# Kernel tuning notes

Measured on AMD Instinct MI355X. Metric: run time of the kernel, lower is better.

Reference implementation:

```python
"""Hybrid decoder trunk: DEPTH layers, each with a gated parallel token-mixing sub-layer and a squared-ReLU MLP sub-layer.

Inputs:
  x         (BATCH, SEQ, D_MODEL) float32   residual stream
  mem       (BATCH, MEM_LEN, D_MODEL) float32  fixed memory tokens
  positions (BATCH, SEQ) int32              absolute token positions (rotary)
  + per-layer learned parameters stacked on a leading DEPTH axis.
Output: (BATCH, SEQ, D_MODEL) residual stream after DEPTH layers.

Per layer:
  h = RMSNorm(x)
  [q/k/v diff | MLA q-latent | MLA kv-latent + rope key | cross q | gate logits] = h @ W_in
  y_diff = DiffAttn(...) @ W_diff_o      (causal differential attention, 8 heads)
  y_mla  = MLA(...)      @ W_mla_o       (causal multi-head latent attention, 8 heads)
  y_mem  = CrossAttn(mem)@ W_cross_o     (4 heads into 256 memory tokens)
  x = x + (sig(g_diff)*y_diff + sig(g_mla)*y_mla + sig(g_mem)*y_mem) @ W_out
  x = x + relu(RMSNorm(x) @ W1)^2 @ W2
"""
import math
import jax, jax.numpy as jnp
from jax import lax
import numpy as np

D_MODEL = 1024
BATCH = 32
SEQ = 2048
DEPTH = 4

MEM_LEN = 256
ROPE_THETA = 10000.0
EPS = 1e-6
Q_BLOCK = 128
MAX_POS_OFFSET = 4096

DIFF_HEADS = 8
DIFF_HEAD_DIM = 64
DIFF_V_DIM = 2 * DIFF_HEAD_DIM
DIFF_QK_W = DIFF_HEADS * 2 * DIFF_HEAD_DIM
DIFF_V_W = DIFF_HEADS * DIFF_V_DIM

MLA_HEADS = 8
MLA_Q_LORA = 384
MLA_KV_LORA = 256
MLA_NOPE_DIM = 64
MLA_ROPE_DIM = 32
MLA_V_DIM = 64
MLA_QK_DIM = MLA_NOPE_DIM + MLA_ROPE_DIM
MLA_V_W = MLA_HEADS * MLA_V_DIM

CROSS_HEADS = 4
CROSS_HEAD_DIM = 128
CROSS_W = CROSS_HEADS * CROSS_HEAD_DIM

N_BRANCHES = 3
D_FF = 4 * D_MODEL

IN_SIZES = (DIFF_QK_W, DIFF_QK_W, DIFF_V_W, MLA_Q_LORA, MLA_KV_LORA + MLA_ROPE_DIM, CROSS_W, N_BRANCHES * D_MODEL)
IN_WIDTH = sum(IN_SIZES)


def rmsnorm(x, gain):
    xf = x.astype(jnp.float32)
    y = xf * lax.rsqrt(jnp.mean(xf * xf, axis=-1, keepdims=True) + EPS)
    return (y * gain.astype(jnp.float32)).astype(x.dtype)


def rotary_tables(positions, dim):
    inv_freq = ROPE_THETA ** (-jnp.arange(0, dim, 2, dtype=jnp.float32) / dim)
    ang = positions.astype(jnp.float32)[..., None] * inv_freq
    return jnp.cos(ang), jnp.sin(ang)


def rotary(x, cos, sin):
    xf = x.astype(jnp.float32)
    x1, x2 = jnp.split(xf, 2, axis=-1)
    return jnp.concatenate([x1 * cos - x2 * sin, x2 * cos + x1 * sin], axis=-1).astype(x.dtype)


def causal_block_attention(q, k, v, scale):
    """q,k: (B,S,H,M,Dk) with M softmax maps per head; v: (B,S,H,Dv).
    Returns (B,S,H,M,Dv): for each map m, softmax_causal(q_m k_m^T) v.
    Queries are swept in blocks of Q_BLOCK rows."""
    B, S, H, M, Dk = q.shape
    nb = S // Q_BLOCK
    qb = q.reshape(B, nb, Q_BLOCK, H, M, Dk).transpose(1, 0, 2, 3, 4, 5)
    key_pos = jnp.arange(S)

    def one_block(args):
        q_blk, blk = args
        s = jnp.einsum('bqhmd,bkhmd->bhmqk', q_blk, k).astype(jnp.float32) * scale
        q_pos = blk * Q_BLOCK + jnp.arange(Q_BLOCK)
        mask = key_pos[None, :] <= q_pos[:, None]
        s = jnp.where(mask, s, -jnp.inf)
        p = jax.nn.softmax(s, axis=-1).astype(v.dtype)
        return jnp.einsum('bhmqk,bkhd->bqhmd', p, v)

    out = lax.map(one_block, (qb, jnp.arange(nb)))
    return out.transpose(1, 0, 2, 3, 4, 5).reshape(B, S, H, M, v.shape[-1])


def diff_attention(q, k, v, q_gain, k_gain, lam_vecs, out_gain, cos, sin, layer_idx):
    B, S, _ = q.shape
    q = q.reshape(B, S, DIFF_HEADS, 2, DIFF_HEAD_DIM)
    k = k.reshape(B, S, DIFF_HEADS, 2, DIFF_HEAD_DIM)
    v = v.reshape(B, S, DIFF_HEADS, DIFF_V_DIM)
    c, s_ = cos[:, :, None, None, :], sin[:, :, None, None, :]
    q = rotary(rmsnorm(q, q_gain), c, s_)
    k = rotary(rmsnorm(k, k_gain), c, s_)
    o = causal_block_attention(q, k, v, DIFF_HEAD_DIM ** -0.5)
    lam_init = 0.8 - 0.6 * math.exp(-0.3 * layer_idx)
    lv = lam_vecs.astype(jnp.float32)
    lam = jnp.exp(jnp.sum(lv[0] * lv[1])) - jnp.exp(jnp.sum(lv[2] * lv[3])) + lam_init
    o = o[:, :, :, 0, :] - lam.astype(o.dtype) * o[:, :, :, 1, :]
    o = rmsnorm(o, out_gain) * (1.0 - lam_init)
    return o.reshape(B, S, DIFF_V_W)


def latent_attention(c_q, c_kv_kr, qa_gain, w_qb, kva_gain, w_kvb, q_gain, k_gain, cos, sin):
    B, S, _ = c_q.shape
    q = (rmsnorm(c_q, qa_gain) @ w_qb).reshape(B, S, MLA_HEADS, MLA_QK_DIM)
    q_nope, q_rope = jnp.split(q, [MLA_NOPE_DIM], axis=-1)
    q_rope = rotary(q_rope, cos[:, :, None, :], sin[:, :, None, :])
    c_kv, k_rope = jnp.split(c_kv_kr, [MLA_KV_LORA], axis=-1)
    kv = (rmsnorm(c_kv, kva_gain) @ w_kvb).reshape(B, S, MLA_HEADS, MLA_NOPE_DIM + MLA_V_DIM)
    k_nope, v = jnp.split(kv, [MLA_NOPE_DIM], axis=-1)
    k_rope = rotary(k_rope, cos, sin)
    k_rope = jnp.broadcast_to(k_rope[:, :, None, :], (B, S, MLA_HEADS, MLA_ROPE_DIM))
    q = rmsnorm(jnp.concatenate([q_nope, q_rope], axis=-1), q_gain)
    k = rmsnorm(jnp.concatenate([k_nope, k_rope], axis=-1), k_gain)
    o = causal_block_attention(q[:, :, :, None, :], k[:, :, :, None, :], v, MLA_QK_DIM ** -0.5)
    return o.reshape(B, S, MLA_V_W)


def memory_cross_attention(q, mem_n, w_mem_kv, q_gain, k_gain):
    B, S, _ = q.shape
    q = rmsnorm(q.reshape(B, S, CROSS_HEADS, CROSS_HEAD_DIM), q_gain)
    kv = (mem_n @ w_mem_kv).reshape(B, mem_n.shape[1], 2, CROSS_HEADS, CROSS_HEAD_DIM)
    k = rmsnorm(kv[:, :, 0], k_gain)
    v = kv[:, :, 1]
    s = jnp.einsum('bshd,bmhd->bhsm', q, k).astype(jnp.float32) * (CROSS_HEAD_DIM ** -0.5)
    p = jax.nn.softmax(s, axis=-1).astype(v.dtype)
    o = jnp.einsum('bhsm,bmhd->bshd', p, v)
    return o.reshape(B, S, CROSS_W)


def setup_inputs(seed: int = 0) -> dict:
    key = jax.random.key(seed)
    ks = iter(jax.random.split(key, 40))
    L = DEPTH

    def nrm(shape, fan_in, scale=1.0):
        return jax.random.normal(next(ks), shape, jnp.float32) * (scale * fan_in ** -0.5)

    def gain(shape):
        return 1.0 + 0.02 * jax.random.normal(next(ks), shape, jnp.float32)

    res_scale = (2 * DEPTH) ** -0.5
    x = jax.random.normal(next(ks), (BATCH, SEQ, D_MODEL), jnp.float32)
    mem = jax.random.normal(next(ks), (BATCH, MEM_LEN, D_MODEL), jnp.float32)
    offset = jax.random.randint(next(ks), (BATCH, 1), 0, MAX_POS_OFFSET, dtype=jnp.int32)
    positions = (offset + jnp.arange(SEQ, dtype=jnp.int32)[None, :]).astype(jnp.int32)
    return {
        "x": x,
        "mem": mem,
        "positions": positions,
        "g_mix": gain((L, D_MODEL)),
        "w_in": nrm((L, D_MODEL, IN_WIDTH), D_MODEL),
        "b_gate": 0.01 * jax.random.normal(next(ks), (L, N_BRANCHES * D_MODEL), jnp.float32),
        "diff_q_gain": gain((L, DIFF_HEAD_DIM)),
        "diff_k_gain": gain((L, DIFF_HEAD_DIM)),
        "diff_lambda": 0.1 * jax.random.normal(next(ks), (L, 4, DIFF_HEAD_DIM), jnp.float32),
        "diff_out_gain": gain((L, DIFF_V_DIM)),
        "w_diff_o": nrm((L, DIFF_V_W, D_MODEL), DIFF_V_W),
        "mla_qa_gain": gain((L, MLA_Q_LORA)),
        "w_mla_qb": nrm((L, MLA_Q_LORA, MLA_HEADS * MLA_QK_DIM), MLA_Q_LORA),
        "mla_kva_gain": gain((L, MLA_KV_LORA)),
        "w_mla_kvb": nrm((L, MLA_KV_LORA, MLA_HEADS * (MLA_NOPE_DIM + MLA_V_DIM)), MLA_KV_LORA),
        "mla_q_gain": gain((L, MLA_QK_DIM)),
        "mla_k_gain": gain((L, MLA_QK_DIM)),
        "w_mla_o": nrm((L, MLA_V_W, D_MODEL), MLA_V_W),
        "mem_gain": gain((L, D_MODEL)),
        "w_mem_kv": nrm((L, D_MODEL, 2 * CROSS_W), D_MODEL),
        "cross_q_gain": gain((L, CROSS_HEAD_DIM)),
        "cross_k_gain": gain((L, CROSS_HEAD_DIM)),
        "w_cross_o": nrm((L, CROSS_W, D_MODEL), CROSS_W),
        "w_out": nrm((L, D_MODEL, D_MODEL), D_MODEL, res_scale),
        "g_mlp": gain((L, D_MODEL)),
        "w_mlp1": nrm((L, D_MODEL, D_FF), D_MODEL),
        "w_mlp2": nrm((L, D_FF, D_MODEL), D_FF, res_scale),
    }


def reference(x, mem, positions, g_mix, w_in, b_gate, diff_q_gain, diff_k_gain, diff_lambda,
              diff_out_gain, w_diff_o, mla_qa_gain, w_mla_qb, mla_kva_gain, w_mla_kvb,
              mla_q_gain, mla_k_gain, w_mla_o, mem_gain, w_mem_kv, cross_q_gain, cross_k_gain,
              w_cross_o, w_out, g_mlp, w_mlp1, w_mlp2):
    B, S, D = x.shape
    cos_d, sin_d = rotary_tables(positions, DIFF_HEAD_DIM)
    cos_r, sin_r = rotary_tables(positions, MLA_ROPE_DIM)
    split_idx = np.cumsum(IN_SIZES)[:-1].tolist()

    for l in range(DEPTH):
        h = rmsnorm(x, g_mix[l])
        dq, dk, dv, c_q, c_kv_kr, xq, gate_logits = jnp.split(h @ w_in[l], split_idx, axis=-1)

        y_diff = diff_attention(dq, dk, dv, diff_q_gain[l], diff_k_gain[l], diff_lambda[l],
                                diff_out_gain[l], cos_d, sin_d, l) @ w_diff_o[l]
        y_mla = latent_attention(c_q, c_kv_kr, mla_qa_gain[l], w_mla_qb[l], mla_kva_gain[l],
                                 w_mla_kvb[l], mla_q_gain[l], mla_k_gain[l], cos_r, sin_r) @ w_mla_o[l]
        mem_n = rmsnorm(mem, mem_gain[l])
        y_mem = memory_cross_attention(xq, mem_n, w_mem_kv[l], cross_q_gain[l], cross_k_gain[l]) @ w_cross_o[l]

        gates = jax.nn.sigmoid((gate_logits + b_gate[l]).reshape(B, S, N_BRANCHES, D))
        merged = gates[:, :, 0] * y_diff + gates[:, :, 1] * y_mla + gates[:, :, 2] * y_mem
        x = x + merged @ w_out[l]

        u = rmsnorm(x, g_mlp[l]) @ w_mlp1[l]
        x = x + jnp.square(jax.nn.relu(u)) @ w_mlp2[l]
    return x
```

## Files before the change

### kernel.hip

```cpp
#include <hip/hip_runtime.h>
#include <hip/hip_cooperative_groups.h>
#include <stdint.h>
#include <stdio.h>
#define NO_D 1
namespace cg = cooperative_groups;

typedef unsigned short bf16_t;
using bf16x8 = __attribute__((ext_vector_type(8))) short;
using f32x16 = __attribute__((ext_vector_type(16))) float;
typedef unsigned u4 __attribute__((ext_vector_type(4)));
typedef unsigned u2 __attribute__((ext_vector_type(2)));
typedef float f4 __attribute__((ext_vector_type(4)));
#define DI __device__ __forceinline__
#define MFMA(a, b, c) __builtin_amdgcn_mfma_f32_32x32x16_bf16((a), (b), (c), 0, 0, 0)

constexpr int T = 65536, DM = 1024, NB = 32, SEQ = 2048, NL = 4, MEML = 256, MEMR = NB * MEML;
constexpr int NTHR = 512;
constexpr int DUP_K = -1;
constexpr float EPSV = 1e-6f;
constexpr int WIN_N = 7424;
constexpr int WIN_GATE0 = 4352;

constexpr size_t MiB = 1024ull * 1024ull;
constexpr size_t OFF_XB = 0;
// ... 24 lines not shown
constexpr size_t W_MO = W_DO + 1024 * 1024;
constexpr size_t W_CO = W_MO + 1024 * 768;
constexpr size_t W_OUT = W_CO + 1024 * 512;
constexpr size_t W_1 = W_OUT + 1024 * 1024;
constexpr size_t W_2 = W_1 + 4096 * 1024;
constexpr size_t W_END = W_2 + 4096 * 1024;
constexpr size_t WS_NEED = OFF_W + W_END * 2;

constexpr int LDS_ROW = 144;
constexpr int CS_LD = 132;
constexpr int CS_BYTES = 256 * CS_LD * 4;
constexpr int RS_OFF = 2 * 512 * LDS_ROW;
constexpr int LDS_BYTES = RS_OFF + 1024;

__constant__ float INVF64[32] = {1.000000000e+00f,7.498942614e-01f,5.623413324e-01f,4.216965139e-01f,3.162277639e-01f,2.371373773e-01f,1.778279394e-01f,1.333521307e-01f,1.000000015e-01f,7.498941571e-02f,5.623413250e-02f,4.216965288e-02f,3.162277490e-02f,2.371373773e-02f,1.778279431e-02f,1.333521493e-02f,9.999999776e-03f,7.498941850e-03f,5.623413250e-03f,4.216964822e-03f,3.162277630e-03f,2.371373586e-03f,1.778279431e-03f,1.333521446e-03f,1.000000047e-03f,7.498942432e-04f,5.623413017e-04f,4.216965172e-04f,3.162277571e-04f,2.371373703e-04f,1.778279402e-04f,1.333521504e-04f};
__constant__ float INVF32[16] = {1.000000000e+00f,5.623413324e-01f,3.162277639e-01f,1.778279394e-01f,1.000000015e-01f,5.623413250e-02f,3.162277490e-02f,1.778279431e-02f,9.999999776e-03f,5.623413250e-03f,3.162277630e-03f,1.778279431e-03f,1.000000047e-03f,5.623413017e-04f,3.162277571e-04f,1.778279402e-04f};

struct Params {
  const float* in[27];
  float* out;
  char* ws;
  int ph_lo, ph_hi;
  int dupk, per;
};

typedef __bf16 bf2_t __attribute__((ext_vector_type(2)));
typedef float fl2_t __attribute__((ext_vector_type(2)));
DI unsigned pack2(float a, float b) { fl2_t f = {a, b}; bf2_t r = __builtin_convertvector(f, bf2_t); return __builtin_bit_cast(unsigned, r); }
DI u4 pack8(const float* v) { u4 u; u.x = pack2(v[0], v[1]); u.y = pack2(v[2], v[3]); u.z = pack2(v[4], v[5]); u.w = pack2(v[6], v[7]); return u; }
DI int ltid() { int t = threadIdx.x; asm volatile("" : "+v"(t)); return t; }
DI int crow(int i, int h) { return (i & 3) + 8 * (i >> 2) + 4 * h; }
DI void rot_cs(int pos, float invf, float& c, float& s) {
  const float ang = (float)pos * invf;
  double rev = (double)ang * 0.15915494309189535;
  rev -= floor(rev);
  const float rf = (float)rev;
  c = __builtin_amdgcn_cosf(rf);
  s = __builtin_amdgcn_sinf(rf);
}
DI void load8(const float* Cs, int r, int q, float* v) {
  const f4 a = *(const f4*)(Cs + r * CS_LD + q * 8);
  const f4 b = *(const f4*)(Cs + r * CS_LD + q * 8 + 4);
  v[0] = a.x; v[1] = a.y; v[2] = a.z; v[3] = a.w; v[4] = b.x; v[5] = b.y; v[6] = b.z; v[7] = b.w;
}

template <int MI, int NI, int WGN, bool FDB>
DI void gemm_mainloop(const bf16_t* __restrict__ A, int lda, const bf16_t* __restrict__ B, int ldb, int K, f32x16 (&acc)[MI][NI], char* smem) {
  constexpr int BM = (8 / WGN) * MI * 32, BN = WGN * NI * 32;
  constexpr int ASZ = BM * 64, STAGE = (BM + BN) * 64;
  constexpr int NGA = BM / 128, NGB = BN / 128, NLD = NGA + NGB;
  static_assert(4 * STAGE <= RS_OFF, "ring");
  const int tid = ltid(), lane = tid & 63, wave = tid >> 6, l31 = lane & 31, h = lane >> 5;
  const int wu = __builtin_amdgcn_readfirstlane(wave);
  const int wm = wave / WGN, wn = wave % WGN;
  const int lrow = lane >> 2, lchk = (lane & 3) ^ ((lane >> 4) & 3);
  const bf16_t* ga = A + (size_t)(wu * NGA * 16 + lrow) * lda + lchk * 8;
  const bf16_t* gb = B + (size_t)(wu * NGB * 16 + lrow) * ldb + lchk * 8;
#pragma unroll
  for (int mi = 0; mi < MI; ++mi)
#pragma unroll
    for (int ni = 0; ni < NI; ++ni)
#pragma unroll
      for (int i = 0; i < 16; ++i) acc[mi][ni][i] = 0.f;
  auto issue = [&](int j) {
    char* st = smem + (j & 3) * STAGE;
    const int k0 = j * 32;
#pragma unroll
    for (int i = 0; i < NGA; ++i)
      __builtin_amdgcn_global_load_lds((const unsigned*)(ga + (size_t)(i * 16) * lda + k0), (unsigned*)(st + (wu * NGA + i) * 1024), 16, 0, 0);
#pragma unroll
    for (int i = 0; i < NGB; ++i)
      __builtin_amdgcn_global_load_lds((const unsigned*)(gb + (size_t)(i * 16) * ldb + k0), (unsigned*)(st + ASZ + (wu * NGB + i) * 1024), 16, 0, 0);
  };
  asm volatile("s_waitcnt vmcnt(0)" ::: "memory");
  __syncthreads();
  const int nk = K >> 5;
  issue(0); issue(1); issue(2);
  const int sw = (l31 >> 2) & 3;
  const int oa = (wm * MI * 32 + l31) * 64, ob = ASZ + (wn * NI * 32 + l31) * 64;
  const int c0 = ((0 + h) ^ sw) * 16, c1 = ((2 + h) ^ sw) * 16;
#pragma unroll 1
  for (int j = 0; j < nk; ++j) {
    if (j + 2 < nk) asm volatile("s_waitcnt vmcnt(%0)" ::"n"(2 * NLD) : "memory");
    else if (j + 1 < nk) asm volatile("s_waitcnt vmcnt(%0)" ::"n"(NLD) : "memory");
    else asm volatile("s_waitcnt vmcnt(0)" ::: "memory");
    asm volatile("s_waitcnt lgkmcnt(0)" ::: "memory");
    __builtin_amdgcn_s_barrier();
    if (j + 3 < nk) issue(j + 3);
    const char* st = smem + (j & 3) * STAGE;
    const char* pa = st + oa;
    const char* pb = st + ob;
    bf16x8 fa0[MI], fb0[NI], fa1[MI], fb1[NI];
#pragma unroll
    for (int mi = 0; mi < MI; ++mi) fa0[mi] = *(const bf16x8*)(pa + mi * 2048 + c0);
#pragma unroll
    for (int ni = 0; ni < NI; ++ni) fb0[ni] = *(const bf16x8*)(pb + ni * 2048 + c0);
    if (FDB) {
#pragma unroll
      for (int mi = 0; mi < MI; ++mi) fa1[mi] = *(const bf16x8*)(pa + mi * 2048 + c1);
#pragma unroll
      for (int ni = 0; ni < NI; ++ni) fb1[ni] = *(const bf16x8*)(pb + ni * 2048 + c1);
    }
#pragma unroll
    for (int mi = 0; mi < MI; ++mi)
#pragma unroll
      for (int ni = 0; ni < NI; ++ni) acc[mi][ni] = MFMA(fa0[mi], fb0[ni], acc[mi][ni]);
    __builtin_amdgcn_sched_barrier(0);
    if (!FDB) {
#pragma unroll
      for (int mi = 0; mi < MI; ++mi) fa1[mi] = *(const bf16x8*)(pa + mi * 2048 + c1);
#pragma unroll
      for (int ni = 0; ni < NI; ++ni) fb1[ni] = *(const bf16x8*)(pb + ni * 2048 + c1);
    }
#pragma unroll
    for (int mi = 0; mi < MI; ++mi)
#pragma unroll
      for (int ni = 0; ni < NI; ++ni) acc[mi][ni] = MFMA(fa1[mi], fb1[ni], acc[mi][ni]);
    __builtin_amdgcn_sched_barrier(0);
  }
  asm volatile("s_waitcnt lgkmcnt(0)" ::: "memory");
  __builtin_amdgcn_s_barrier();
}

using f32x4v = __attribute__((ext_vector_type(4))) float;
DI int lds_byte8(int r, int c) {
  const int st = (r >> 4) * 2 + (c >> 5), rr = r & 15, cc = c & 31, ob = rr * 64 + cc * 2;
  return st * 1024 + (ob ^ (((ob >> 9) & 1) << 5));
}
DI void stage_rc8(int b, int& R, int& C) {
  const int st = b / 1024, sb = b % 1024, swz = sb ^ (((sb >> 9) & 1) << 5);
  R = (st >> 1) * 16 + swz / 64; C = (st & 1) * 32 + (swz % 64) / 2;
}
DI void gemm8p(const bf16_t* __restrict__ A, const bf16_t* __restrict__ Bt, int K, f32x4v (&acc)[2][2][4][2], char* smem) {
  constexpr int BK8 = 64, HALF8 = 128, HTB = HALF8 * BK8 * 2;
  const int tid = ltid(), wid = tid >> 6, lane = tid & 63, wr = wid >> 2, wc = wid & 3, fr = lane & 15, fq = lane >> 4;
  const int wu8 = __builtin_amdgcn_readfirstlane(wid);
  unsigned goff[2];
#pragma unroll
  for (int i_ = 0; i_ < 2; ++i_) { int r_, c_; stage_rc8(tid * 16 + i_ * 8192, r_, c_); goff[i_] = (unsigned)(r_ * K + c_); }
  const int lfrag = ((fr * 64 + fq * 16) ^ ((fr >> 3) << 5));
  const char* la = smem + wr * 8192 + lfrag;
  const char* lb = smem + 4 * HTB + wc * 4096 + lfrag;
#define SA8(b, h) ((b) * 2 + (h))
#define SB8(b, h) (4 + (b) * 2 + (h))
#define STAGE8(Q, BASE, br, kt) do { const bf16_t* sb_ = (BASE) + ((long)(br) * K + (long)(kt) * BK8); \
    _Pragma("unroll") for (int i_ = 0; i_ < 2; ++i_) \
      __builtin_amdgcn_global_load_lds((const unsigned*)(sb_ + goff[i_]), (unsigned*)(smem + (Q) * HTB + i_ * 8192 + wu8 * 1024), 16, 0, 0); } while (0)
#define LDA8(dst, b, h) _Pragma("unroll") for (int m = 0; m < 4; ++m) _Pragma("unroll") for (int k = 0; k < 2; ++k) \
    dst[m][k] = *(const bf16x8*)(la + ((b) * 2 + (h)) * HTB + (m * 2 + k) * 1024)
#define LDB8(dst, b, h) _Pragma("unroll") for (int n = 0; n < 2; ++n) _Pragma("unroll") for (int k = 0; k < 2; ++k) \
    dst[n][k] = *(const bf16x8*)(lb + ((b) * 2 + (h)) * HTB + (n * 2 + k) * 1024)
#define MMA8(ai, bj, At_, Bt_) do { __builtin_amdgcn_s_setprio(1); \
    _Pragma("unroll") for (int m = 0; m < 4; ++m) _Pragma("unroll") for (int n = 0; n < 2; ++n) _Pragma("unroll") for (int k = 0; k < 2; ++k) \
      acc[ai][bj][m][n] = __builtin_amdgcn_mfma_f32_16x16x32_bf16(At_[m][k], Bt_[n][k], acc[ai][bj][m][n], 0, 0, 0); \
    __builtin_amdgcn_s_setprio(0); } while (0)
#define WAIT_V8(n) asm volatile("s_waitcnt vmcnt(" #n ")" ::: "memory")
#define WAIT_L8(n) asm volatile("s_waitcnt lgkmcnt(" #n ")" ::: "memory")
#define BAR8 __builtin_amdgcn_s_barrier()
#define SCHED8 __builtin_amdgcn_sched_barrier(0)
#pragma unroll
  for (int a = 0; a < 2; ++a)
#pragma unroll
    for (int b = 0; b < 2; ++b)
#pragma unroll
      for (int m = 0; m < 4; ++m)
#pragma unroll
        for (int n = 0; n < 2; ++n) acc[a][b][m][n] = f32x4v{0.f, 0.f, 0.f, 0.f};
  bf16x8 At[4][2], B0[2][2], B1[2][2];
  const int nt = K / BK8;
  asm volatile("s_waitcnt vmcnt(0)" ::: "memory");
  __syncthreads();
  STAGE8(SB8(0, 0), Bt, 0, 0); STAGE8(SA8(0, 0), A, 0, 0);
  STAGE8(SB8(0, 1), Bt, HALF8, 0); STAGE8(SA8(0, 1), A, HALF8, 0);
  if (wr == 1) BAR8;
  WAIT_V8(4); BAR8;
  STAGE8(SB8(1, 0), Bt, 0, 1); STAGE8(SA8(1, 0), A, 0, 1); STAGE8(SB8(1, 1), Bt, HALF8, 1);
  WAIT_V8(6); BAR8;
#pragma unroll 1
  for (int t = 0; t < nt - 2; t += 2) {
    LDB8(B0, 0, 0); SCHED8; LDA8(At, 0, 0); STAGE8(SA8(1, 1), A, HALF8, t + 1);
    WAIT_L8(8); BAR8; WAIT_L8(0); MMA8(0, 0, At, B0); BAR8; SCHED8;
    LDB8(B1, 0, 1); STAGE8(SB8(0, 0), Bt, 0, t + 2);
    BAR8; WAIT_L8(0); MMA8(0, 1, At, B1); BAR8;
    LDA8(At, 0, 1); STAGE8(SA8(0, 0), A, 0, t + 2);
    BAR8; WAIT_L8(0); MMA8(1, 0, At, B0); BAR8; SCHED8;
    STAGE8(SB8(0, 1), Bt, HALF8, t + 2);
    WAIT_V8(6); BAR8; MMA8(1, 1, At, B1); BAR8;
    LDB8(B0, 1, 0); SCHED8; LDA8(At, 1, 0); STAGE8(SA8(0, 1), A, HALF8, t + 2);
    WAIT_L8(8); BAR8; WAIT_L8(0); MMA8(0, 0, At, B0); BAR8; SCHED8;
    LDB8(B1, 1, 1); STAGE8(SB8(1, 0), Bt, 0, t + 3);
    BAR8; WAIT_L8(0); MMA8(0, 1, At, B1); BAR8;
    LDA8(At, 1, 1); STAGE8(SA8(1, 0), A, 0, t + 3);
    BAR8; WAIT_L8(0); MMA8(1, 0, At, B0); BAR8; SCHED8;
    STAGE8(SB8(1, 1), Bt, HALF8, t + 3);
    WAIT_V8(6); BAR8; MMA8(1, 1, At, B1); BAR8;
  }
  { LDB8(B0, 0, 0); LDA8(At, 0, 0); STAGE8(SA8(1, 1), A, HALF8, nt - 1);
    BAR8; WAIT_L8(0); MMA8(0, 0, At, B0); BAR8;
    LDB8(B1, 0, 1); BAR8; WAIT_L8(0); MMA8(0, 1, At, B1); BAR8;
    LDA8(At, 0, 1); WAIT_V8(4); BAR8; WAIT_L8(0); MMA8(1, 0, At, B0); MMA8(1, 1, At, B1); BAR8; }
  { LDB8(B0, 1, 0); LDA8(At, 1, 0); WAIT_V8(2); BAR8; WAIT_L8(0); MMA8(0, 0, At, B0); BAR8;
    LDB8(B1, 1, 1); WAIT_V8(0); BAR8; WAIT_L8(0); MMA8(0, 1, At, B1); BAR8;
    LDA8(At, 1, 1); BAR8; WAIT_L8(0); MMA8(1, 0, At, B0); MMA8(1, 1, At, B1); BAR8; }
  if (wr == 0) BAR8;
  asm volatile("s_waitcnt lgkmcnt(0)" ::: "memory");
  BAR8;
#undef SA8
#undef SB8
#undef STAGE8
#undef LDA8
#undef LDB8
#undef MMA8
#undef WAIT_V8
#undef WAIT_L8
#undef BAR8
#undef SCHED8
}

DI void fill_rs(float* rs, const float* ssq, int nparts, int pstride, int row0, float invK) {
  const int t = ltid();
  if (t < 256) {
    float r = 1.f;
    if (ssq) {
      float s = 0.f;
      for (int p = 0; p < nparts; ++p) s += ssq[(size_t)p * pstride + row0 + t];
      r = rsqrtf(s * invK + EPSV);
    }
    rs[t] = r;
  }
}

enum { EP_HEADROT = 0, EP_VT, EP_PLAIN, EP_KROPE, EP_NORM128, EP_QB, EP_KVB, EP_RES, EP_MLP1, EP_YTMP, EP_GATE };

struct Tile {
  int epi, row0, cb;
  bf16_t* dst; int ldd;
  const float* gain;
  float* ssq_out;
  const float* xsrc;
  float oscale;
  const bf16_t* ysrc;
  int accum;
};

DI void map_regular(int it, int bid, int NCB, int& rb, int& CB) {
  const int xcd = bid & 7, slot = bid >> 3;
  const int c = xcd * NCB + it;
  const int cgrp = c >> 5, rgrp = c & 31;
  rb = rgrp * 8 + (slot >> 2);
  CB = cgrp * 4 + (slot & 3);
}

template <int DK, int DV, int NM, bool CAUSAL>
DI void attn_block(const bf16_t* __restrict__ Q, int ldq, const bf16_t* __restrict__ Kg, int ldk, const bf16_t* __restrict__ Vt, int ldv,
                   int nkt, int q0, bf16_t* O, int ldo, float sc, float lam, const float* og, float omul, char* smem) {
  constexpr int KW = NM * DK, KCHV = KW / 8;
  constexpr int KBYTES = 64 * 256, VBYTES = DV * 128, STAGE = KBYTES + VBYTES;
  constexpr int NVI = DV / 64;
  constexpr int NLD = 2 + NVI;
  static_assert(KCHV <= 16 && 4 * STAGE <= RS_OFF, "lds");
  constexpr int NKC16 = DK / 16, NDVB = DV / 32;
  const int tid = ltid(), lane = tid & 63, wave = tid >> 6, h = lane >> 5, l31 = lane & 31;
  const int wq = (NM == 2) ? (wave & 3) : wave;
  const int mymap = (NM == 2) ? (wave >> 2) : 0;
  const int q0w = q0 + wq * 32;

  bf16x8 qf[NKC16];
  {
    const bf16_t* qp = Q + (size_t)(wq * 32 + l31) * ldq + mymap * DK + h * 8;
#pragma unroll
    for (int kc = 0; kc < NKC16; ++kc) qf[kc] = *(const bf16x8*)(qp + kc * 16);
#pragma unroll
    for (int kc = 0; kc < NKC16; ++kc) asm volatile("" : "+v"(qf[kc]));
  }
  f32x16 o[NDVB];
#pragma unroll
  for (int d = 0; d < NDVB; ++d)
#pragma unroll
    for (int i = 0; i < 16; ++i) o[d][i] = 0.f;
  f32x16 lacc;
#pragma unroll
  for (int i = 0; i < 16; ++i) lacc[i] = 0.f;
  u4 onesu; onesu.x = onesu.y = onesu.z = onesu.w = 0x3F803F80u;
  const bf16x8 ones = __builtin_bit_cast(bf16x8, onesu);

  const int wu = __builtin_amdgcn_readfirstlane(wave);
  const int krow = lane >> 4, kslot = lane & 15;
  const int vrow = lane >> 3, vslot = lane & 7;
  auto issue = [&](int kt) {
    char* st = smem + (kt & 3) * STAGE;
#pragma unroll
    for (int i = 0; i < 2; ++i) {
      const int r = (wu * 2 + i) * 4 + krow;
      const int c = kslot ^ (r & 15);
      if (KCHV == 16 || c < KCHV)
        __builtin_amdgcn_global_load_lds((const unsigned*)(Kg + (size_t)(kt * 64 + r) * ldk + c * 8), (unsigned*)(st + (wu * 2 + i) * 1024), 16, 0, 0);
    }
#pragma unroll
    for (int i = 0; i < NVI; ++i) {
      const int d = (wu * NVI + i) * 8 + vrow;
      const int c = vslot ^ ((d >> 1) & 7);
      __builtin_amdgcn_global_load_lds((const unsigned*)(Vt + (size_t)d * ldv + kt * 64 + c * 8), (unsigned*)(st + KBYTES + (wu * NVI + i) * 1024), 16, 0, 0);
    }
  };
  asm volatile("s_waitcnt vmcnt(0)" ::: "memory");
  __syncthreads();
  if (0 < nkt) issue(0);
// ... 295 lines not shown
            const f4 a = *(const f4*)kr, b = *(const f4*)(kr + 4);
            v[0] = a.x; v[1] = a.y; v[2] = a.z; v[3] = a.w; v[4] = b.x; v[5] = b.y; v[6] = b.z; v[7] = b.w;
          } else {
#pragma unroll
            for (int e = 0; e < 8; ++e) v[e] = 0.f;
          }
        }
        float ss = 0.f;
#pragma unroll
        for (int e = 0; e < 8; ++e) ss += v[e] * v[e];
        ss += __shfl_xor(ss, 1); ss += __shfl_xor(ss, 2); ss += __shfl_xor(ss, 4); ss += __shfl_xor(ss, 8);
        const float rn = rsqrtf(ss * (1.f / 96) + EPSV);
        if (q < 12) {
#pragma unroll
          for (int e = 0; e < 8; ++e) v[e] *= rn * t.oscale * t.gain[q * 8 + e];
          *(u4*)(t.dst + (size_t)row * 768 + t.cb * 96 + q * 8) = pack8(v);
        }
      } break;
      case EP_RES: {
        const float* xs = t.xsrc + (size_t)row * 1024 + t.cb * 128 + q * 8;
        const f4 a = *(const f4*)xs, b = *(const f4*)(xs + 4);
        v[0] += a.x; v[1] += a.y; v[2] += a.z; v[3] += a.w; v[4] += b.x; v[5] += b.y; v[6] += b.z; v[7] += b.w;
        float ss = 0.f;
#pragma unroll
        for (int e = 0; e < 8; ++e) ss += v[e] * v[e];
        ss += __shfl_xor(ss, 1); ss += __shfl_xor(ss, 2); ss += __shfl_xor(ss, 4); ss += __shfl_xor(ss, 8);
        float* xo = p.out + (size_t)row * 1024 + t.cb * 128 + q * 8;
        *(f4*)xo = f4{v[0], v[1], v[2], v[3]};
        *(f4*)(xo + 4) = f4{v[4], v[5], v[6], v[7]};
        *(u4*)(t.dst + (size_t)row * 1024 + t.cb * 128 + q * 8) = pack8(v);
        if (q == 0) t.ssq_out[row] = ss;
      } break;
      case EP_YTMP: {
        *(u4*)(t.dst + (size_t)r * 256 + t.cb * 128 + q * 8) = pack8(v);
      } break;
      case EP_GATE: {
        const u4 yu = *(const u4*)(t.ysrc + (size_t)r * 256 + q * 8);
        const f4 ba = *(const f4*)(t.gain + q * 8), bb = *(const f4*)(t.gain + q * 8 + 4);
        bf16_t* mp_ = t.dst + (size_t)row * 1024 + t.cb * 128 + q * 8;
        u4 mu; mu.x = mu.y = mu.z = mu.w = 0u;
        if (t.accum) mu = *(const u4*)mp_;
        const float bs[8] = {ba.x, ba.y, ba.z, ba.w, bb.x, bb.y, bb.z, bb.w};
        const unsigned yw[4] = {yu.x, yu.y, yu.z, yu.w}, mw[4] = {mu.x, mu.y, mu.z, mu.w};
#pragma unroll
        for (int e = 0; e < 8; ++e) {
          const float g = 1.f / (1.f + __expf(-(v[e] + bs[e])));
          const float y = __uint_as_float((e & 1) ? (yw[e >> 1] & 0xffff0000u) : (yw[e >> 1] << 16));
          const float m = __uint_as_float((e & 1) ? (mw[e >> 1] & 0xffff0000u) : (mw[e >> 1] << 16));
          v[e] = m + g * y;
        }
        *(u4*)mp_ = pack8(v);
      } break;
      case EP_MLP1: {
#pragma unroll
        for (int e = 0; e < 8; ++e) { const float u = fmaxf(v[e], 0.f); v[e] = u * u; }
        *(u4*)(t.dst + (size_t)row * t.ldd + t.cb * 128 + q * 8) = pack8(v);
      } break;
      default: break;
    }
  }
  if (t.epi == EP_KVB) {
    bf16_t* VMT = (bf16_t*)(p.ws + OFF_VMT);
    const int c = tid >> 3, r8 = tid & 7;
    const int b = t.row0 >> 11, s0 = t.row0 & 2047;
    bf16_t* d = VMT + ((size_t)(b * 512 + t.cb * 64 + c)) * SEQ + s0 + r8 * 32;
#pragma unroll
    for (int j = 0; j < 4; ++j) {
      float v[8];
#pragma unroll
      for (int e = 0; e < 8; ++e) { const int r = r8 * 32 + j * 8 + e; v[e] = Cs[r * CS_LD + 64 + c] * rs[r]; }
      bf16_t* d16 = d + (j >> 1) * 16;
      u2 lo, hi; lo.x = pack2(v[0], v[1]); lo.y = pack2(v[2], v[3]); hi.x = pack2(v[4], v[5]); hi.y = pack2(v[6], v[7]);
      *(u2*)(d16 + ((j & 1) ? 4 : 0)) = lo;
      *(u2*)(d16 + ((j & 1) ? 12 : 8)) = hi;
    }
  }
}

__global__ void __launch_bounds__(NTHR) mega_fwd(Params p) {
  __shared__ __attribute__((aligned(16))) char smem[LDS_BYTES];
  cg::grid_group grid = cg::this_grid();
  const int G = gridDim.x, bid = blockIdx.x;
  for (int ph = p.ph_lo; ph < p.ph_hi; ++ph) {
      char* ws = p.ws; asm volatile("" : "+s"(ws));
    bf16_t* XB = (bf16_t*)(ws + OFF_XB);   bf16_t* QD = (bf16_t*)(ws + OFF_QD);   bf16_t* KD = (bf16_t*)(ws + OFF_KD);
    bf16_t* VDT = (bf16_t*)(ws + OFF_VDT); bf16_t* CQ = (bf16_t*)(ws + OFF_CQ);   bf16_t* CKV = (bf16_t*)(ws + OFF_CKV);
    bf16_t* XQ = (bf16_t*)(ws + OFF_XQ);   bf16_t* QM = (bf16_t*)(ws + OFF_QM);   bf16_t* KM = (bf16_t*)(ws + OFF_KM);
    bf16_t* VMT = (bf16_t*)(ws + OFF_VMT); bf16_t* MEMB = (bf16_t*)(ws + OFF_MEMB); bf16_t* KC = (bf16_t*)(ws + OFF_KC);
    bf16_t* VCT = (bf16_t*)(ws + OFF_VCT); bf16_t* W = (bf16_t*)(ws + OFF_W);     bf16_t* U = (bf16_t*)(ws + OFF_U);
    bf16_t* MERGED = KD;
    float* SSQX = (float*)(ws + OFF_SSQX); float* SSQCQ = (float*)(ws + OFF_SSQCQ); float* SSQCKV = (float*)(ws + OFF_SSQCKV);
    float* SSQMEM = (float*)(ws + OFF_SSQMEM);

    if (ph == 0) {
      phase_init(p);
      prep_range(p, 0, 0, 5152, smem);
    } else {
      const int l = (ph - 1) / p.per, kr = (ph - 1) % p.per;
      const int k = (kr > p.dupk) ? kr - (p.per - 7) : kr;
#ifndef NO_GEMM
      if (k == 0 || k == 1 || k == 3 || k == 4 || k == 5 || k == 6) {
        int nits = 0, total = 0;
        if (k == 0) { nits = 18; total = 4480; if (l > 0) prep_range(p, l, 4128, 5152, smem); }
        else if (k == 1) { nits = 8; total = 2048; }
        else if (k == 3) { nits = 24; total = 1024; }
        else if (k == 4) { nits = 4; total = 1024; }
        else if (k == 5) { nits = 16; total = 4096; if (l + 1 < NL) prep_range(p, l + 1, 0, 3104, smem); }
        else { nits = 4; total = 1024; if (l + 1 < NL) prep_range(p, l + 1, 3104, 4128, smem); }
        const bool xmap = (G == 256);
        if (!xmap) nits = ((total + G - 1) / G) * ((k == 3) ? 6 : 1);
#pragma unroll 1
        for (int it = 0; it < nits; ++it) {
          int list = 0, rb = -1, CB = 0;
          if (xmap) {
            if (k == 0) {
              if (it < 16) map_regular(it, bid, 16, rb, CB);
              else if (it == 16) { rb = bid; CB = 16; }
              else if (bid < 128) { list = 1; rb = bid >> 2; CB = bid & 3; }
            } else if (k == 1) { list = it >> 2; map_regular(it & 3, bid, 4, rb, CB); }
            else if (k == 3) map_regular(it / 6, bid, 4, rb, CB);
            else if (k == 5) map_regular(it, bid, 16, rb, CB);
            else map_regular(it, bid, 4, rb, CB);
          } else {
            const int li = ((k == 3) ? (it / 6) : it) * G + bid;
            if (li < total) {
              if (k == 0) { if (li < 4352) { rb = li / 17; CB = li % 17; } else { list = 1; rb = (li - 4352) >> 2; CB = (li - 4352) & 3; } }
              else if (k == 1) { list = li >> 10; rb = (li & 1023) >> 2; CB = li & 3; }
              else if (k == 5) { rb = li >> 4; CB = li & 15; }
              else { rb = li >> 2; CB = li & 3; }
            }
          }
          if (rb < 0) continue;
          const int row0 = rb * 256;
          const bf16_t* Ap; const bf16_t* Bp; int lda, Kd;
          const float* ssq = nullptr; int nparts = 0, pstride = T; float invK = 0.f;
          if (k == 0) {
            if (list == 0) { Ap = XB + (size_t)row0 * 1024; lda = 1024; Bp = W + W_IN + (size_t)CB * 256 * 1024; Kd = 1024; ssq = SSQX; nparts = 8; invK = 1.f / 1024; }
            else           { Ap = MEMB + (size_t)row0 * 1024; lda = 1024; Bp = W + W_MEM + (size_t)CB * 256 * 1024; Kd = 1024; ssq = SSQMEM; nparts = 1; pstride = 0; invK = 1.f / 1024; }
          } else if (k == 1) {
            if (list == 0) { Ap = CQ + (size_t)row0 * 384; lda = 384; Bp = W + W_QB + (size_t)CB * 256 * 384; Kd = 384; ssq = SSQCQ; nparts = 3; invK = 1.f / 384; }
            else           { Ap = CKV + (size_t)row0 * 256; lda = 256; Bp = W + W_KVB + (size_t)CB * 256 * 256; Kd = 256; ssq = SSQCKV; nparts = 2; invK = 1.f / 256; }
          } else if (k == 3) {
            const int st = it % 6, br = st >> 1;
            if (st & 1)       { Ap = XB + (size_t)row0 * 1024; lda = 1024; Bp = W + W_IN + (size_t)(WIN_GATE0 + br * 1024 + CB * 256) * 1024; Kd = 1024; ssq = SSQX; nparts = 8; invK = 1.f / 1024; }
            else if (br == 0) { Ap = QD + (size_t)row0 * 1024; lda = 1024; Bp = W + W_DO + (size_t)CB * 256 * 1024; Kd = 1024; }
            else if (br == 1) { Ap = QM + (size_t)row0 * 768;  lda = 768;  Bp = W + W_MO + (size_t)CB * 256 * 768;  Kd = 768; }
            else              { Ap = XQ + (size_t)row0 * 512;  lda = 512;  Bp = W + W_CO + (size_t)CB * 256 * 512;  Kd = 512; }
          } else if (k == 4) { Ap = MERGED + (size_t)row0 * 1024; lda = 1024; Bp = W + W_OUT + (size_t)CB * 256 * 1024; Kd = 1024; }
          else if (k == 5)   { Ap = XB + (size_t)row0 * 1024; lda = 1024; Bp = W + W_1 + (size_t)CB * 256 * 1024; Kd = 1024; ssq = SSQX; nparts = 8; invK = 1.f / 1024; }
          else               { Ap = U + (size_t)row0 * 4096; lda = 4096; Bp = W + W_2 + (size_t)CB * 256 * 4096; Kd = 4096; }
          f32x4v acc[2][2][4][2];
          gemm8p(Ap, Bp, Kd, acc, smem);
          float* Cs = (float*)smem;
#pragma unroll 1
          for (int half = 0; half < 2; ++half) {
            if (half) __syncthreads();
            {
              const int tq = ltid(); const int lane = tq & 63, wave = tq >> 6, wr = wave >> 2, wc = wave & 3, fr = lane & 15, fq = lane >> 4;
#pragma unroll
              for (int ai = 0; ai < 2; ++ai)
#pragma unroll
                for (int m = 0; m < 4; ++m)
#pragma unroll
                  for (int n = 0; n < 2; ++n)
#pragma unroll
                    for (int j = 0; j < 4; ++j)
                      Cs[(ai * 128 + wr * 64 + m * 16 + fq * 4 + j) * CS_LD + wc * 32 + n * 16 + fr] = half ? acc[ai][1][m][n][j] : acc[ai][0][m][n][j];
            }
            if (half == 0) fill_rs((float*)(smem + RS_OFF), ssq, nparts, pstride, row0, invK);
            __syncthreads();
            const int cb = CB * 2 + half;
            Tile t;
            t.row0 = row0; t.cb = cb; t.epi = EP_PLAIN;
            t.dst = nullptr; t.ldd = 0; t.gain = nullptr; t.ssq_out = nullptr; t.xsrc = nullptr; t.oscale = 1.f; t.ysrc = nullptr; t.accum = 0;
            if (k == 0) {
              if (list == 0) {
                if (cb < 8)       { t.epi = EP_HEADROT; t.cb = cb; t.dst = QD; t.ldd = 1024; t.gain = p.in[6] + l * 64; t.oscale = 0.125f * 1.4426950408889634f; }
                else if (cb < 16) { t.epi = EP_HEADROT; t.cb = cb - 8; t.dst = KD; t.ldd = 1024; t.gain = p.in[7] + l * 64; }
                else if (cb < 24) { t.epi = EP_VT; t.cb = cb - 16; const int b = row0 >> 11, s0 = row0 & 2047; t.dst = VDT + ((size_t)(b * 1024 + (cb - 16) * 128)) * SEQ + s0; t.ldd = SEQ; }
                else if (cb < 27) { t.epi = EP_PLAIN; t.cb = cb - 24; t.dst = CQ; t.ldd = 384; t.ssq_out = SSQCQ + (size_t)(cb - 24) * T; }
                else if (cb < 29) { t.epi = EP_PLAIN; t.cb = cb - 27; t.dst = CKV; t.ldd = 256; t.ssq_out = SSQCKV + (size_t)(cb - 27) * T; }
                else if (cb == 29) { t.epi = EP_KROPE; t.cb = 0; }
                else              { t.epi = EP_NORM128; t.cb = cb - 30; t.dst = XQ; t.ldd = 512; t.gain = p.in[20] + l * 128; t.oscale = 0.08838834764831845f * 1.4426950408889634f; }
              } else {
                if (cb < 4) { t.epi = EP_NORM128; t.cb = cb; t.dst = KC; t.ldd = 512; t.gain = p.in[21] + l * 128; }
                else        { t.epi = EP_VT; t.cb = cb - 4; t.dst = VCT + ((size_t)(rb * 512 + (cb - 4) * 128)) * MEML; t.ldd = MEML; }
              }
            } else if (k == 1) {
              if (list == 0) { t.epi = EP_QB; t.dst = QM; t.gain = p.in[15] + l * 96; t.oscale = 0.10206207261596575f * 1.4426950408889634f; }
              else           { t.epi = EP_KVB; t.dst = KM; t.gain = p.in[16] + l * 96; }
            } else if (k == 3) {
              const int st = it % 6, br = st >> 1;
              bf16_t* YS = VDT + (size_t)blockIdx.x * 65536;
              if (st & 1) { t.epi = EP_GATE; t.dst = MERGED; t.ysrc = YS + half * 128; t.gain = p.in[5] + (size_t)l * 3072 + br * 1024 + cb * 128; t.accum = (br > 0); }
              else        { t.epi = EP_YTMP; t.dst = YS; t.cb = half; }
            } else if (k == 4) { t.epi = EP_RES; t.dst = XB; t.xsrc = (l == 0) ? p.in[0] : p.out; t.ssq_out = SSQX + (size_t)cb * T; }
            else if (k == 5)   { t.epi = EP_MLP1; t.dst = U; t.ldd = 4096; }
            else               { t.epi = EP_RES; t.dst = XB; t.xsrc = p.out; t.ssq_out = SSQX + (size_t)cb * T; }
            run_epilogue(p, t, smem);
          }
        }
      } else
#endif
#ifndef NO_ATT
      if (k == 2) {
        float lam;
        const float lam_init = 0.8f - 0.6f * expf(-0.3f * (float)l);
        {
          const int lane = ltid() & 63;
          const float* lv = p.in[8] + l * 256;
          float sa = lv[lane] * lv[64 + lane], sb = lv[128 + lane] * lv[192 + lane];
#pragma unroll
          for (int m = 32; m >= 1; m >>= 1) { sa += __shfl_xor(sa, m); sb += __shfl_xor(sb, m); }
          lam = expf(sa) - expf(sb) + lam_init;
        }
        const float L2E = 1.4426950408889634f;
#pragma unroll 1
        for (int it = 0; it < ((G == 256) ? 16 : (4096 + G - 1) / G); ++it) {
          int w;
          if (G == 256) {
            const int xcd = bid & 7, slot = bid >> 3;
            if (it < 8)       w = ((it * 32 + (slot >> 3) * 8 + xcd) << 3) + (slot & 7);
            else if (it < 12) w = 2048 + ((((it - 8) * 64 + (slot >> 2) * 8 + xcd) << 2) + (slot & 3));
            else              w = 3072 + ((((it - 12) * 32 + (slot >> 3) * 8 + xcd) << 3) + (slot & 7));
          } else { w = it * G + bid; if (w >= 4096) continue; }
#ifndef NO_A1
          if (w < 2048) {
            const int bh = w >> 3, j = w & 7, b = bh >> 3, hh = bh & 7;
#pragma unroll 1
            for (int half = 0; half < 2; ++half) {
              const int qb = half ? j : 15 - j;
              const int q0 = qb * 128;
              bf16_t* Qp = QD + ((size_t)(b * SEQ + q0)) * 1024 + hh * 128;
              attn_block<64, 128, 2, true>(Qp, 1024, KD + (size_t)b * SEQ * 1024 + hh * 128, 1024, VDT + ((size_t)(b * 1024 + hh * 128)) * SEQ, SEQ,
                                            (q0 + 128) >> 6, q0, Qp, 1024, 0.125f * L2E, lam, p.in[9] + l * 128, 1.f - lam_init, smem);
            }
          } else
#endif
#ifndef NO_A2
          if (w < 3072) {
            const int wj = w - 2048; const int bh = wj >> 2, j = wj & 3, b = bh >> 3, hh = bh & 7;
#pragma unroll 1
            for (int half = 0; half < 2; ++half) {
              const int qb = half ? j : 7 - j;
              const int q0 = qb * 256;
              bf16_t* Qp = QM + ((size_t)(b * SEQ + q0)) * 768 + hh * 96;
              attn_block<96, 64, 1, true>(Qp, 768, KM + (size_t)b * SEQ * 768 + hh * 96, 768, VMT + ((size_t)(b * 512 + hh * 64)) * SEQ, SEQ,
                                           (q0 + 256) >> 6, q0, Qp, 768, 0.10206207261596575f * L2E, 0.f, nullptr, 1.f, smem);
            }
          } else
#endif
#ifndef NO_A3
          {
            const int wj = w - 3072; const int bh = wj >> 3, qb = wj & 7, b = bh >> 2, hh = bh & 3;
            const int q0 = qb * 256;
            bf16_t* Qp = XQ + ((size_t)(b * SEQ + q0)) * 512 + hh * 128;
            attn_block<128, 128, 1, false>(Qp, 512, KC + (size_t)b * MEML * 512 + hh * 128, 512, VCT + ((size_t)(b * 512 + hh * 128)) * MEML, MEML,
                                            4, q0, Qp, 512, 0.08838834764831845f * L2E, 0.f, nullptr, 1.f, smem);
          }
#endif
          {}
        }
      } else
#endif
#ifndef NO_D
      if (k == 3) {
        float* Cs = (float*)smem;
        float* rs = (float*)(smem + RS_OFF);
#pragma unroll 1
        for (int it = 0; it < ((G == 256) ? 8 : (2048 + G - 1) / G); ++it) {
          int rb, cb;
          if (G == 256) map_regular(it, bid, 8, rb, cb);
          else { const int li = it * G + bid; if (li >= 2048) continue; rb = li >> 3; cb = li & 7; }
          const int tidd = ltid(); const int lane = tidd & 63, wave = tidd >> 6, wm = wave >> 1, wn = wave & 1, h = lane >> 5;
          const int row0 = rb * 256, col0 = cb * 128;
          __syncthreads();
          fill_rs(rs, SSQX, 8, T, row0, 1.f / 1024);
          f32x16 acc[2][2];
          unsigned gp[2][2][8], mp[2][2][8];
#pragma unroll
          for (int mi = 0; mi < 2; ++mi)
#pragma unroll
            for (int ni = 0; ni < 2; ++ni)
#pragma unroll
              for (int i = 0; i < 8; ++i) mp[mi][ni][i] = 0u;
#pragma unroll 1
          for (int st = 0; st < 6; ++st) {
            const int br = st >> 1, half = st & 1;
            const bf16_t* Ab; const bf16_t* Bb; int Kb;
            if (half == 0)    { Ab = XB + (size_t)row0 * 1024; Bb = W + W_IN + (size_t)(WIN_GATE0 + br * 1024 + col0) * 1024; Kb = 1024; }
            else if (br == 0) { Ab = QD + (size_t)row0 * 1024; Bb = W + W_DO + (size_t)col0 * 1024; Kb = 1024; }
            else if (br == 1) { Ab = QM + (size_t)row0 * 768;  Bb = W + W_MO + (size_t)col0 * 768;  Kb = 768; }
            else              { Ab = XQ + (size_t)row0 * 512;  Bb = W + W_CO + (size_t)col0 * 512;  Kb = 512; }
            gemm_mainloop<2, 2, 2, false>(Ab, Kb, Bb, Kb, Kb, acc, smem);
            if (half == 0) {
              const float* bg = p.in[5] + (size_t)l * 3072 + br * 1024 + col0 + wn * 64 + (lane & 31);
              const float bgv0 = bg[0], bgv1 = bg[32];
#pragma unroll
              for (int mi = 0; mi < 2; ++mi) {
                float rsv[16];
#pragma unroll
                for (int i = 0; i < 16; ++i) rsv[i] = rs[wm * 64 + mi * 32 + crow(i, h)];
#pragma unroll
                for (int ni = 0; ni < 2; ++ni) {
                  const float bgv = ni ? bgv1 : bgv0;
#pragma unroll
                  for (int i = 0; i < 16; i += 2) {
                    const float z0 = acc[mi][ni][i] * rsv[i] + bgv;
                    const float z1 = acc[mi][ni][i + 1] * rsv[i + 1] + bgv;
                    gp[mi][ni][i >> 1] = pack2(1.f / (1.f + __expf(-z0)), 1.f / (1.f + __expf(-z1)));
                  }
                }
                __builtin_amdgcn_sched_barrier(0);
              }
            } else {
#pragma unroll
              for (int mi = 0; mi < 2; ++mi)
#pragma unroll
                for (int ni = 0; ni < 2; ++ni)
#pragma unroll
// ... 61 lines not shown
```

Measured before the change: 18.77 ms.

## Transpose MFMA operands and fuse MLP1/gate epilogues directly from registers

Swaps the A/B operands of the 16x16x32 MFMA, so each lane holds four consecutive columns of one row instead of four rows of one column. This lets the generic epilogue write float4 vectors into shared memory. For the W1 GEMM (squared-ReLU) and the gated-merge GEMMs, a new register-direct epilogue applies the norm scale, activation or sigmoid gating and writes packed bf16 straight to global memory, skipping the shared-memory staging round trip. Branch outputs are stashed per block in a scratch region (reusing the VDT buffer) and combined with the gate in the next stage. This risks aliasing VDT while it is still live, and depends on the same block processing both stages of a pair.

```diff
diff --git a/kernel.hip b/kernel.hip
--- a/kernel.hip
+++ b/kernel.hip
@@ -200,7 +200,7 @@
     dst[n][k] = *(const bf16x8*)(lb + ((b) * 2 + (h)) * HTB + (n * 2 + k) * 1024)
 #define MMA8(ai, bj, At_, Bt_) do { __builtin_amdgcn_s_setprio(1); \
     _Pragma("unroll") for (int m = 0; m < 4; ++m) _Pragma("unroll") for (int n = 0; n < 2; ++n) _Pragma("unroll") for (int k = 0; k < 2; ++k) \
-      acc[ai][bj][m][n] = __builtin_amdgcn_mfma_f32_16x16x32_bf16(At_[m][k], Bt_[n][k], acc[ai][bj][m][n], 0, 0, 0); \
+      acc[ai][bj][m][n] = __builtin_amdgcn_mfma_f32_16x16x32_bf16(Bt_[n][k], At_[m][k], acc[ai][bj][m][n], 0, 0, 0); \
     __builtin_amdgcn_s_setprio(0); } while (0)
 #define WAIT_V8(n) asm volatile("s_waitcnt vmcnt(" #n ")" ::: "memory")
 #define WAIT_L8(n) asm volatile("s_waitcnt lgkmcnt(" #n ")" ::: "memory")
@@ -802,6 +802,55 @@
           f32x4v acc[2][2][4][2];
           gemm8p(Ap, Bp, Kd, acc, smem);
           float* Cs = (float*)smem;
+          if (k == 5 || k == 3) {
+            float* rsL = (float*)(smem + RS_OFF);
+            fill_rs(rsL, ssq, nparts, pstride, row0, invK);
+            __syncthreads();
+            const int tq = ltid(); const int lane = tq & 63, wave = tq >> 6, wr = wave >> 2, wc = wave & 3, fr = lane & 15, fq = lane >> 4;
+            const int st = it % 6, br = st >> 1;
+            bf16_t* YS = VDT + (size_t)blockIdx.x * 65536;
+#pragma unroll
+            for (int ai = 0; ai < 2; ++ai)
+#pragma unroll
+              for (int m = 0; m < 4; ++m) {
+                const int row = ai * 128 + wr * 64 + m * 16 + fr;
+                const float rsv = rsL[row];
+#pragma unroll
+                for (int bj = 0; bj < 2; ++bj)
+#pragma unroll
+                  for (int n = 0; n < 2; ++n) {
+                    const int col = bj * 128 + wc * 32 + n * 16 + fq * 4;
+                    const f32x4v a4 = acc[ai][bj][m][n];
+                    float o4[4];
+                    if (k == 5) {
+#pragma unroll
+                      for (int j = 0; j < 4; ++j) { const float u = fmaxf(a4[j] * rsv, 0.f); o4[j] = u * u; }
+                      u2 w; w.x = pack2(o4[0], o4[1]); w.y = pack2(o4[2], o4[3]);
+                      *(u2*)(U + (size_t)(row0 + row) * 4096 + CB * 256 + col) = w;
+                    } else if (!(st & 1)) {
+                      u2 w; w.x = pack2(a4[0], a4[1]); w.y = pack2(a4[2], a4[3]);
+                      *(u2*)(YS + (size_t)row * 256 + col) = w;
+                    } else {
+                      const f4 bs = *(const f4*)(p.in[5] + (size_t)l * 3072 + br * 1024 + CB * 256 + col);
+                      const u2 yu = *(const u2*)(YS + (size_t)row * 256 + col);
+                      bf16_t* mp_ = MERGED + (size_t)(row0 + row) * 1024 + CB * 256 + col;
+                      u2 mu; mu.x = mu.y = 0u;
+                      if (br > 0) mu = *(const u2*)mp_;
+                      const float bsv[4] = {bs.x, bs.y, bs.z, bs.w};
+                      const unsigned yw[2] = {yu.x, yu.y}, mw[2] = {mu.x, mu.y};
+#pragma unroll
+                      for (int j = 0; j < 4; ++j) {
+                        const float g = 1.f / (1.f + __expf(-(a4[j] * rsv + bsv[j])));
+                        const float y = __uint_as_float((j & 1) ? (yw[j >> 1] & 0xffff0000u) : (yw[j >> 1] << 16));
+                        const float mv = __uint_as_float((j & 1) ? (mw[j >> 1] & 0xffff0000u) : (mw[j >> 1] << 16));
+                        o4[j] = mv + g * y;
+                      }
+                      u2 w; w.x = pack2(o4[0], o4[1]); w.y = pack2(o4[2], o4[3]);
+                      *(u2*)mp_ = w;
+                    }
+                  }
+              }
+          } else
 #pragma unroll 1
           for (int half = 0; half < 2; ++half) {
             if (half) __syncthreads();
@@ -812,10 +861,12 @@
 #pragma unroll
                 for (int m = 0; m < 4; ++m)
 #pragma unroll
-                  for (int n = 0; n < 2; ++n)
-#pragma unroll
-                    for (int j = 0; j < 4; ++j)
-                      Cs[(ai * 128 + wr * 64 + m * 16 + fq * 4 + j) * CS_LD + wc * 32 + n * 16 + fr] = half ? acc[ai][1][m][n][j] : acc[ai][0][m][n][j];
+                  for (int n = 0; n < 2; ++n) {
+                    f32x4v v4;
+#pragma unroll
+                    for (int j = 0; j < 4; ++j) v4[j] = half ? acc[ai][1][m][n][j] : acc[ai][0][m][n][j];
+                    *(f32x4v*)(Cs + (ai * 128 + wr * 64 + m * 16 + fr) * CS_LD + wc * 32 + n * 16 + fq * 4) = v4;
+                  }
             }
             if (half == 0) fill_rs((float*)(smem + RS_OFF), ssq, nparts, pstride, row0, invK);
             __syncthreads();
```

New measurement: 18.58 ms. Within noise of the previous version (-1.0%).
